# Performance work log

Measured on AMD Instinct MI355X. Metric: run time of the kernel, lower is better.

The kernel has to match this reference:

```python
"""Two layers of a hybrid diffusion / flow-matching backbone over latent tokens.

Inputs:
  x      (BATCH, SEQ, D_MODEL)     noisy latent tokens, flattened grid (row = t // GRID_W, col = t % GRID_W)
  c      (BATCH, D_MODEL)          per-sample conditioning vector (timestep + pooled condition)
  ctx    (BATCH, CTX_LEN, D_MODEL) context tokens, an un-noised prefix through the same trunk weights
  c_ctx  (D_MODEL,)                learned constant conditioning vector for context tokens
  + per-layer parameters stacked along a leading DEPTH axis.
Output:
  (BATCH, SEQ, D_MODEL) latent stream after the final RMSNorm.

Each layer: adaLN-modulated RMSNorm -> one combined input projection whose columns feed three
parallel token mixers (2-D Fourier mixing, 2-D neighbourhood attention with context keys,
chunked spatial-gating MLP) plus per-channel merge gates -> per-branch projections to D_MODEL,
sigmoid-gated sum, one output projection -> gated residual; then adaLN-modulated RMSNorm ->
gated MLP with a centred depthwise convolution -> gated residual.
"""
import jax, jax.numpy as jnp
from jax import lax
import numpy as np

D_MODEL = 2048
BATCH = 4
SEQ = 4096
DEPTH = 2

GRID_W = 64
CTX_LEN = 256
HEAD_DIM = 128
F_GROUPS = 4
F_W = F_GROUPS * HEAD_DIM
NA_HEADS = 8
NA_W = NA_HEADS * HEAD_DIM
NA_KH = 8
NA_KW = 16
C_GROUPS = 4
C_W = C_GROUPS * HEAD_DIM
CHUNK = 128
D_FF = 5632
CONV_W = 3
EPS = 1e-6
NEG_INF = -1e30

OFF_F = 0
OFF_Q = OFF_F + F_W
OFF_K = OFF_Q + NA_W
OFF_V = OFF_K + NA_W
OFF_C = OFF_V + NA_W
OFF_GATE = OFF_C + 2 * C_W
IN_W = OFF_GATE + 3 * D_MODEL


def rms_norm(x, w):
    x32 = x.astype(jnp.float32)
    y = x32 * lax.rsqrt(jnp.mean(x32 * x32, axis=-1, keepdims=True) + EPS)
    return (y * w.astype(jnp.float32)).astype(x.dtype)


def modulate(h, shift, scale):
    return h * (1 + scale) + shift


def split_proj(p):
    return (p[..., OFF_F:OFF_Q], p[..., OFF_Q:OFF_K], p[..., OFF_K:OFF_V],
            p[..., OFF_V:OFF_C], p[..., OFF_C:OFF_GATE], p[..., OFF_GATE:])


def fourier_mix(xf):
    b, n, _ = xf.shape
    xg = xf.astype(jnp.float32).reshape(b, n, F_GROUPS, HEAD_DIM)
    y = jnp.fft.fftn(xg, axes=(1, 3), norm="ortho").real
    return y.reshape(b, n, F_W).astype(xf.dtype)


def spatial_gating(z, norm_w, ws, bs):
    b, n, _ = z.shape
    z = jax.nn.gelu(z, approximate=False)
    u, v = jnp.split(z, 2, axis=-1)
    v32 = v.astype(jnp.float32).reshape(b, n, C_GROUPS, HEAD_DIM)
    v32 = (v32 - v32.mean(-1, keepdims=True)) * lax.rsqrt(v32.var(-1, keepdims=True) + EPS)
    vn = (v32.reshape(b, n, C_W) * norm_w.astype(jnp.float32)).astype(z.dtype)
    vc = vn.reshape(b, n // CHUNK, CHUNK, C_GROUPS, HEAD_DIM)
    sp = jnp.einsum('gij,bcjgd->bcigd', ws, vc) + bs.T[:, :, None]
    return u * sp.reshape(b, n, C_W)


def depthwise_conv(x, w, bias):
    n = x.shape[1]
    pad = CONV_W // 2
    xp = jnp.pad(x, ((0, 0), (pad, pad), (0, 0)))
    y = bias
    for tap in range(CONV_W):
        y = y + xp[:, tap:tap + n] * w[tap]
    return y


def conv_ffn(h, w_up, conv_w, conv_b, w_down):
    a, gv = jnp.split(h @ w_up, 2, axis=-1)
    a = depthwise_conv(a, conv_w, conv_b)
    return (jax.nn.silu(a) * gv) @ w_down


def context_attention(q, k, v):
    b, l, _ = q.shape
    qh = q.reshape(b, l, NA_HEADS, HEAD_DIM)
    kh = k.reshape(b, l, NA_HEADS, HEAD_DIM)
    vh = v.reshape(b, l, NA_HEADS, HEAD_DIM)
    s = jnp.einsum('bqhd,bkhd->bhqk', qh, kh, preferred_element_type=jnp.float32) * (HEAD_DIM ** -0.5)
    p = jax.nn.softmax(s, axis=-1).astype(v.dtype)
    return jnp.einsum('bhqk,bkhd->bqhd', p, vh).reshape(b, l, NA_W)


def neighborhood_attention(q, k, v, k_ctx, v_ctx, rpb):
    b, s, _ = q.shape
    rows = s // GRID_W
    kh = min(NA_KH, rows)
    scale = HEAD_DIM ** -0.5
    qg = q.reshape(b, rows, GRID_W, NA_HEADS, HEAD_DIM)
    kg = k.reshape(b, rows, GRID_W, NA_HEADS, HEAD_DIM)
    vg = v.reshape(b, rows, GRID_W, NA_HEADS, HEAD_DIM)
    kc = k_ctx.reshape(b, -1, NA_HEADS, HEAD_DIM)
    vc = v_ctx.reshape(b, -1, NA_HEADS, HEAD_DIM)
    cols = np.arange(GRID_W)
    c_start = np.clip(cols - NA_KW // 2, 0, GRID_W - NA_KW)
    col_in = (cols[None, :] >= c_start[:, None]) & (cols[None, :] < c_start[:, None] + NA_KW)
    dc_idx = np.clip(cols[None, :] - cols[:, None] + NA_KW - 1, 0, 2 * NA_KW - 2)

    def row_block(r):
        r_start = jnp.clip(r - kh // 2, 0, rows - kh)
        k_blk = lax.dynamic_slice_in_dim(kg, r_start, kh, axis=1)
        v_blk = lax.dynamic_slice_in_dim(vg, r_start, kh, axis=1)
        q_row = lax.dynamic_index_in_dim(qg, r, axis=1, keepdims=False)
        s_win = jnp.einsum('bqhd,bkwhd->bhqkw', q_row, k_blk,
                           preferred_element_type=jnp.float32) * scale
        dr_idx = r_start + jnp.arange(kh) - r + NA_KH - 1
        bias = rpb[:, dr_idx[None, :, None], dc_idx[:, None, :]]
        s_win = jnp.where(col_in[:, None, :], s_win + bias.astype(jnp.float32), NEG_INF)
        s_ctx = jnp.einsum('bqhd,blhd->bhql', q_row, kc,
                           preferred_element_type=jnp.float32) * scale
        scores = jnp.concatenate([s_win.reshape(b, NA_HEADS, GRID_W, kh * GRID_W), s_ctx], axis=-1)
        p = jax.nn.softmax(scores, axis=-1).astype(v.dtype)
        p_win = p[..., :kh * GRID_W].reshape(b, NA_HEADS, GRID_W, kh, GRID_W)
        p_ctx = p[..., kh * GRID_W:]
        return (jnp.einsum('bhqkw,bkwhd->bqhd', p_win, v_blk)
                + jnp.einsum('bhql,blhd->bqhd', p_ctx, vc))

    out = lax.map(row_block, jnp.arange(rows))
    return jnp.moveaxis(out, 0, 1).reshape(b, s, NA_W)


def gated_merge(f, att, z, gates, norm_w, ws, bs, w_f_out, w_na_out, w_c_out, w_o):
    a_f = fourier_mix(f) @ w_f_out
    a_na = att @ w_na_out
    a_c = spatial_gating(z, norm_w, ws, bs) @ w_c_out
    g_f, g_na, g_c = jnp.split(jax.nn.sigmoid(gates), 3, axis=-1)
    return (g_f * a_f + g_na * a_na + g_c * a_c) @ w_o


def setup_inputs(seed: int = 0) -> dict:
    key = jax.random.key(seed)
    ks = jax.random.split(key, 24)
    f32 = jnp.float32
    nrm = lambda k, shape, s: jax.random.normal(k, shape, f32) * s
    d = D_MODEL
    return {
        "x": nrm(ks[0], (BATCH, SEQ, d), 1.0),
        "c": nrm(ks[1], (BATCH, d), 1.0),
        "ctx": nrm(ks[2], (BATCH, CTX_LEN, d), 1.0),
        "c_ctx": nrm(ks[3], (d,), 1.0),
        "ada_w": nrm(ks[4], (DEPTH, d, 6 * d), 0.5 * d ** -0.5),
        "ada_b": nrm(ks[5], (DEPTH, 6 * d), 0.01),
        "norm1_w": 1.0 + nrm(ks[6], (DEPTH, d), 0.02),
        "norm2_w": 1.0 + nrm(ks[7], (DEPTH, d), 0.02),
        "w_in": nrm(ks[8], (DEPTH, d, IN_W), d ** -0.5),
        "na_rpb": nrm(ks[9], (DEPTH, NA_HEADS, 2 * NA_KH - 1, 2 * NA_KW - 1), 0.1),
        "gmlp_norm_w": 1.0 + nrm(ks[10], (DEPTH, C_W), 0.02),
        "gmlp_ws": nrm(ks[11], (DEPTH, C_GROUPS, CHUNK, CHUNK), CHUNK ** -0.5),
        "gmlp_bs": 1.0 + nrm(ks[12], (DEPTH, C_GROUPS, CHUNK), 0.02),
        "w_f_out": nrm(ks[13], (DEPTH, F_W, d), F_W ** -0.5),
        "w_na_out": nrm(ks[14], (DEPTH, NA_W, d), NA_W ** -0.5),
        "w_c_out": nrm(ks[15], (DEPTH, C_W, d), C_W ** -0.5),
        "w_o": nrm(ks[16], (DEPTH, d, d), d ** -0.5),
        "ffn_up": nrm(ks[17], (DEPTH, d, 2 * D_FF), d ** -0.5),
        "ffn_conv_w": nrm(ks[18], (DEPTH, CONV_W, D_FF), CONV_W ** -0.5),
        "ffn_conv_b": nrm(ks[19], (DEPTH, D_FF), 0.01),
        "ffn_down": nrm(ks[20], (DEPTH, D_FF, d), D_FF ** -0.5),
        "final_norm_w": 1.0 + nrm(ks[21], (d,), 0.02),
    }


def reference(x, c, ctx, c_ctx, ada_w, ada_b, norm1_w, norm2_w, w_in, na_rpb, gmlp_norm_w,
              gmlp_ws, gmlp_bs, w_f_out, w_na_out, w_c_out, w_o, ffn_up, ffn_conv_w, ffn_conv_b,
              ffn_down, final_norm_w):
    xc = ctx
    silu_c = jax.nn.silu(c)
    silu_cc = jax.nn.silu(c_ctx)
    for l in range(DEPTH):
        last = l == DEPTH - 1
        mod_lat = (silu_c @ ada_w[l] + ada_b[l])[:, None, :]
        mod_ctx = silu_cc @ ada_w[l] + ada_b[l]
        sh1, sc1, g1, sh2, sc2, g2 = jnp.split(mod_lat, 6, axis=-1)
        csh1, csc1, cg1, csh2, csc2, cg2 = jnp.split(mod_ctx, 6, axis=-1)
        mix_w = (gmlp_norm_w[l], gmlp_ws[l], gmlp_bs[l], w_f_out[l], w_na_out[l], w_c_out[l], w_o[l])
        ffn_w = (ffn_up[l], ffn_conv_w[l], ffn_conv_b[l], ffn_down[l])

        hc = modulate(rms_norm(xc, norm1_w[l]), csh1, csc1)
        if last:
            k_ctx, v_ctx = jnp.split(hc @ w_in[l][:, OFF_K:OFF_C], 2, axis=-1)
        else:
            f_c, q_c, k_ctx, v_ctx, z_c, gate_c = split_proj(hc @ w_in[l])
            att_c = context_attention(q_c, k_ctx, v_ctx)
            xc = xc + cg1 * gated_merge(f_c, att_c, z_c, gate_c, *mix_w)
            hc2 = modulate(rms_norm(xc, norm2_w[l]), csh2, csc2)
            xc = xc + cg2 * conv_ffn(hc2, *ffn_w)

        h = modulate(rms_norm(x, norm1_w[l]), sh1, sc1)
        f, q, k, v, z, gate = split_proj(h @ w_in[l])
        att = neighborhood_attention(q, k, v, k_ctx, v_ctx, na_rpb[l])
        x = x + g1 * gated_merge(f, att, z, gate, *mix_w)
        h2 = modulate(rms_norm(x, norm2_w[l]), sh2, sc2)
        x = x + g2 * conv_ffn(h2, *ffn_w)
    return rms_norm(x, final_norm_w)
```

## Files before the change

### kernel.hip

```cpp
#include <hip/hip_runtime.h>
#include <hip/hip_cooperative_groups.h>
#include <cstdio>
#include <cstdint>
namespace cg = cooperative_groups;

#define LAS __attribute__((address_space(3)))
typedef unsigned short bf16_t;
typedef short bf16x8 __attribute__((ext_vector_type(8)));
typedef float f32x4 __attribute__((ext_vector_type(4)));
typedef float f32x2 __attribute__((ext_vector_type(2)));
typedef unsigned u32x4 __attribute__((ext_vector_type(4)));
typedef unsigned u32x2 __attribute__((ext_vector_type(2)));

constexpr int DM = 2048, MLAT = 16384, MT = 17408;
constexpr int INW = 10752, DFF = 5632, UPW = 11264;
constexpr int OFF_Q = 512, OFF_K = 1536, OFF_V = 2560, OFF_C = 3584, OFF_G = 4608;
constexpr float EPS = 1e-6f;
constexpr size_t MiB = 1u << 20;
constexpr size_t WS_CTL = 0;
constexpr size_t CTL_ZERO_BYTES = 1 * MiB;
constexpr size_t WS_MODS = 4096;
constexpr size_t WS_BAR = 512 * 1024;
constexpr size_t WS_DFTD = 1 * MiB;
constexpr size_t WS_XC = 2 * MiB;
constexpr size_t WS_WIN = 10 * MiB;
constexpr size_t WS_WBR = 52 * MiB;
constexpr size_t WS_WO = 60 * MiB;
constexpr size_t WS_WUP = 68 * MiB;
constexpr size_t WS_WDN = 112 * MiB;
constexpr size_t WS_XN = 134 * MiB;
constexpr size_t WS_BIG = 202 * MiB;
constexpr size_t WS_HMID = 576 * MiB;
constexpr size_t WS_ZBUF = WS_HMID;
constexpr size_t WS_TT = WS_HMID + 32 * MiB;
constexpr size_t WS_MA = WS_HMID + 36 * MiB;
constexpr size_t WS_U = WS_HMID + 64 * MiB;
constexpr size_t WS_VT = WS_HMID + 96 * MiB;
constexpr size_t WS_DFTC = WS_HMID + 128 * MiB;
constexpr size_t WS_PQTC = WS_HMID + 132 * MiB;
constexpr size_t WS_VTC = WS_HMID + 164 * MiB;
constexpr size_t WS_TMP = WS_HMID;
constexpr size_t WS_END = 763 * MiB;
constexpr int LDS_BYTES = 147456;

#define LDS_WAIT() asm volatile("s_waitcnt lgkmcnt(0)" ::: "memory")
__device__ __forceinline__ unsigned cvt_pk_bf16(float lo, float hi) { unsigned r; asm volatile("v_cvt_pk_bf16_f32 %0, %1, %2" : "=v"(r) : "v"(lo), "v"(hi)); return r; }
__device__ __forceinline__ int fresh_lane() { unsigned z; asm volatile("v_mov_b32 %0, 0" : "=v"(z)); return (int)__builtin_amdgcn_mbcnt_hi(~0u, __builtin_amdgcn_mbcnt_lo(~0u, z)); }
__device__ __forceinline__ float bf2f(unsigned short b) { return __uint_as_float((unsigned)b << 16); }
__device__ __forceinline__ float bflo(unsigned w) { return __uint_as_float(w << 16); }
__device__ __forceinline__ float bfhi(unsigned w) { return __uint_as_float(w & 0xffff0000u); }
__device__ __forceinline__ float shx(float v, int o, int lane) { return __int_as_float(__builtin_amdgcn_ds_bpermute((lane ^ o) << 2, __float_as_int(v))); }
__device__ __forceinline__ float wave_sum(float v, int lane) {
#pragma unroll
    for (int o = 1; o < 64; o <<= 1) v += shx(v, o, lane);
    return v;
}
__device__ __forceinline__ float fsigmoid(float x) { return __builtin_amdgcn_rcpf(1.0f + __builtin_amdgcn_exp2f(-1.44269504089f * x)); }
__device__ __forceinline__ float fsilu(float x) { return x * fsigmoid(x); }
__device__ __forceinline__ f32x2 gelu_pk(f32x2 v) {
    const f32x2 av = __builtin_elementwise_abs(v), d = av * 0.2316418882f + 1.0f;
    f32x2 t; t.x = __builtin_amdgcn_rcpf(d.x); t.y = __builtin_amdgcn_rcpf(d.y);
    f32x2 q = t * 0.5307027145f + (-0.7265760135f); q = q * t + 0.7107068705f; q = q * t + (-0.142248368f); q = q * t + 0.127414796f; q = q * t;
    const f32x2 s = (v * v) * (-0.72134752044f);
    f32x2 e; e.x = __builtin_amdgcn_exp2f(s.x); e.y = __builtin_amdgcn_exp2f(s.y);
    const f32x2 m = v * (q * e), r = v - m;
    f32x2 o; o.x = v.x < 0.f ? m.x : r.x; o.y = v.y < 0.f ? m.y : r.y; return o;
}

namespace pg8 {
constexpr int BM = 256, BK = 64, HALF = 128, HTB = HALF * BK * 2, STAGE_BYTES = 8 * HTB, NXCD = 8, WGM = 8;
__host__ __device__ __forceinline__ int lds_byte(int r, int c) { const int st = (r >> 4) * 2 + (c >> 5), rr = r & 15, cc = c & 31, ob = rr * 64 + cc * 2; return st * 1024 + (ob ^ (((ob >> 9) & 1) << 5)); }
__host__ __device__ __forceinline__ void stage_rc(int b, int& R, int& C) { const int st = b / 1024, sb = b % 1024, swz = sb ^ (((sb >> 9) & 1) << 5); R = (st >> 1) * 16 + swz / 64; C = (st & 1) * 32 + (swz % 64) / 2; }
__host__ __device__ __forceinline__ int perm32(int rho) { const int n = rho >> 4, i = rho & 15; return 8 * (i >> 2) + 4 * n + (i & 3); }

struct Unit { const char* A; const char* B; int nt, pm, pn, aux; };

struct StaticOrder {
    int nM, nN, nwg, G, c;
    __device__ void init(int nM_, int nN_, int G_, int c_) { nM = nM_; nN = nN_; nwg = nM * nN; G = G_; c = c_; }
    __device__ bool next(int i, int& pm, int& pn) const {
        const long L = (long)i * G + c; if (L >= nwg) return false;
        int wgid = (int)L; { const int q = nwg / NXCD, r = nwg % NXCD, xcd = wgid % NXCD, off = wgid / NXCD; wgid = (xcd < r ? xcd * (q + 1) : r * (q + 1) + (xcd - r) * q) + off; }
        const int nig = WGM * nN, gid = wgid / nig, fm = gid * WGM, gsz = (nM - fm) < WGM ? (nM - fm) : WGM;
        pm = fm + ((wgid % nig) % gsz); pn = (wgid % nig) / gsz; return true;
    }
};

template <class Epi, class Sched>
__device__ __forceinline__ void gemm_phase(LAS unsigned char* lds, const int tid, const int lda, const int ldb, const Sched& S, const Epi& E) {
    const int wid = __builtin_amdgcn_readfirstlane(tid >> 6), lane = tid & 63, wr = wid >> 2, wc = wid & 3, fr = lane & 15, fq = lane >> 4;
    unsigned voffA[2], voffB[2];
#pragma unroll
    for (int i = 0; i < 2; ++i) { int R, C; stage_rc(tid * 16 + i * 8192, R, C); const int Rb = Epi::PERM ? ((R & ~31) + perm32(R & 31)) : R;
        voffA[i] = (unsigned)(R * lda + C) * 2u; voffB[i] = (unsigned)(Sched::brow(Rb) * ldb + C) * 2u; }
    const size_t kstep = (size_t)(BK * 2);
    const size_t hstepA = (size_t)HALF * lda * 2, hstepB = (size_t)Sched::BH * ldb * 2;
    const unsigned ldsw = (unsigned)wid * 1024u;
    const int aoff = lds_byte(wr * 64 + fr, fq * 8), boff = lds_byte(wc * 32 + fr, fq * 8);
#define PG8_SA(b, h) (((b) * 2 + (h)) * HTB)
#define PG8_SB(b, h) ((4 + (b) * 2 + (h)) * HTB)
#define PG8_STAGE(bufoff, gbase, voff) do { _Pragma("unroll") for (int _i = 0; _i < 2; ++_i) \
        __builtin_amdgcn_global_load_lds((const unsigned*)((const char*)(gbase) + (voff)[_i]), (LAS unsigned*)(lds + (bufoff) + ldsw + _i * 8192), 16, 0, 0); } while (0)
#define PG8_LDA(dst, b, h) do { _Pragma("unroll") for (int m = 0; m < 4; ++m) _Pragma("unroll") for (int k = 0; k < 2; ++k) dst[m][k] = *(const LAS bf16x8*)(lds + PG8_SA(b, h) + aoff + m * 2048 + k * 1024); } while (0)
#define PG8_LDB(dst, b, h) do { _Pragma("unroll") for (int n = 0; n < 2; ++n) _Pragma("unroll") for (int k = 0; k < 2; ++k) dst[n][k] = *(const LAS bf16x8*)(lds + PG8_SB(b, h) + boff + n * 2048 + k * 1024); } while (0)
#define PG8_MMA(ai, bj, At, Bt) do { __builtin_amdgcn_s_setprio(1); _Pragma("unroll") for (int m = 0; m < 4; ++m) _Pragma("unroll") for (int n = 0; n < 2; ++n) _Pragma("unroll") for (int k = 0; k < 2; ++k) \
        acc[ai][bj][m][n] = __builtin_amdgcn_mfma_f32_16x16x32_bf16(Bt[n][k], At[m][k], acc[ai][bj][m][n], 0, 0, 0); __builtin_amdgcn_s_setprio(0); } while (0)
#define PG8_WAIT_V(n) asm volatile("s_waitcnt vmcnt(" #n ")" ::: "memory")
#define PG8_WAIT_L(n) asm volatile("s_waitcnt lgkmcnt(" #n ")" ::: "memory")
#define PG8_BAR __builtin_amdgcn_s_barrier()
#define PG8_SCHED __builtin_amdgcn_sched_barrier(0)
    Unit cur, nxt; int ui = 0;
    if (!S.next(0, cur)) return;
    f32x4 acc[2][2][4][2];
#pragma unroll
    for (int a = 0; a < 2; ++a)
#pragma unroll
        for (int b = 0; b < 2; ++b)
#pragma unroll
            for (int m = 0; m < 4; ++m)
#pragma unroll
                for (int n = 0; n < 2; ++n) acc[a][b][m][n] = (f32x4){0.f, 0.f, 0.f, 0.f};
    bf16x8 At[4][2], B0[2][2], B1[2][2];
    const char* cA = cur.A; const char* cB = cur.B;
    {
        PG8_STAGE(PG8_SB(0, 0), cB, voffB); PG8_STAGE(PG8_SB(0, 1), cB + hstepB, voffB); PG8_STAGE(PG8_SA(0, 0), cA, voffA); PG8_STAGE(PG8_SA(0, 1), cA + hstepA, voffA);
        if (wr == 1) PG8_BAR;
// ... 502 lines not shown
    }
    __syncthreads();
}
template <bool LAT>
__device__ __forceinline__ void attn_task(bf16_t* proj, const bf16_t* vt, const float* rpb, int t, int lane, const LAS unsigned char* cl) {
    constexpr int NCH = LAT ? 16 : 8, WCH = LAT ? 8 : 0;
    const int fr = lane & 15, fq = lane >> 4;
    int b, h, r = 0, cgp = 0, qrow;
    if (LAT) { cgp = t & 3; r = (t >> 2) & 63; h = (t >> 8) & 7; b = t >> 11; qrow = b * 4096 + r * 64 + cgp * 16 + fr; }
    else { const int qg = t & 15; h = (t >> 4) & 7; b = t >> 7; qrow = MLAT + b * 256 + qg * 16 + fr; }
    bf16_t* qp = proj + (size_t)qrow * INW + OFF_Q + h * 128;
    bf16x8 qf[4];
#pragma unroll
    for (int ks = 0; ks < 4; ++ks) qf[ks] = *(const bf16x8*)(qp + ks * 32 + fq * 8);
    const int rs = r < 4 ? 0 : (r > 60 ? 56 : r - 4);
    const int cb = cgp == 0 ? 0 : (cgp == 1 ? 8 : (cgp == 2 ? 24 : 32));
    float S[NCH][8];
    const int kap = 8 * (fr >> 2) + (fr & 3);
    const bf16_t* kbase = proj + OFF_K + h * 128 + fq * 8;
    bf16x8 kf[2][8];
#define ATT_LOADK(buf, c) do { _Pragma("unroll") for (int tt = 0; tt < 2; ++tt) { \
        if ((c) < WCH) { const int krow = b * 4096 + (rs + (c)) * 64 + cb + kap + 4 * tt; const bf16_t* kp = kbase + (size_t)krow * INW; \
            _Pragma("unroll") for (int ks = 0; ks < 4; ++ks) kf[buf][tt * 4 + ks] = *(const bf16x8*)(kp + ks * 32); } \
        else { const LAS unsigned char* kp = cl + (32 * ((c) - WCH) + kap + 4 * tt) * 256; \
            _Pragma("unroll") for (int ks = 0; ks < 4; ++ks) kf[buf][tt * 4 + ks] = *(const LAS bf16x8*)(kp + (((ks * 4 + fq) ^ fr) * 16)); } } } while (0)
    ATT_LOADK(0, 0);
#pragma unroll
    for (int c = 0; c < NCH; ++c) {
        if (c + 1 < NCH) ATT_LOADK((c + 1) & 1, c + 1);
        __builtin_amdgcn_sched_barrier(0);
#pragma unroll
        for (int tt = 0; tt < 2; ++tt) {
            f32x4 acc = (f32x4){0.f, 0.f, 0.f, 0.f};
#pragma unroll
            for (int ks = 0; ks < 4; ++ks) acc = __builtin_amdgcn_mfma_f32_16x16x32_bf16(kf[c & 1][tt * 4 + ks], qf[ks], acc, 0, 0, 0);
            S[c][4 * tt + 0] = acc[0]; S[c][4 * tt + 1] = acc[1]; S[c][4 * tt + 2] = acc[2]; S[c][4 * tt + 3] = acc[3];
        }
        __builtin_amdgcn_sched_barrier(0);
    }
#undef ATT_LOADK
    if (LAT) {
        const int qc = cgp * 16 + fr; const int cs = qc < 8 ? 0 : (qc > 56 ? 48 : qc - 8);
#pragma unroll
        for (int c = 0; c < WCH; ++c) { const int dr = rs + c - r + 7; const float* rp = rpb + (h * 15 + dr) * 31;
#pragma unroll
            for (int jj = 0; jj < 8; ++jj) { const int kc = cb + 8 * fq + jj; const bool valid = (kc >= cs) && (kc < cs + 16); int dc = kc - qc + 15; dc = dc < 0 ? 0 : (dc > 30 ? 30 : dc);
                const float bias = rp[dc]; S[c][jj] = valid ? S[c][jj] + bias : -1e30f; } }
    }
    float mx = -3.0e38f;
#pragma unroll
    for (int c = 0; c < NCH; ++c)
#pragma unroll
        for (int jj = 0; jj < 8; ++jj) mx = fmaxf(mx, S[c][jj]);
    mx = fmaxf(mx, shx(mx, 16, lane)); mx = fmaxf(mx, shx(mx, 32, lane));
    float sum = 0.f; bf16x8 pf[NCH];
#pragma unroll
    for (int c = 0; c < NCH; ++c) { float p[8];
#pragma unroll
        for (int jj = 0; jj < 8; ++jj) { p[jj] = __builtin_amdgcn_exp2f((S[c][jj] - mx) * 1.44269504089f); sum += p[jj]; }
        u32x4 w; w.x = cvt_pk_bf16(p[0], p[1]); w.y = cvt_pk_bf16(p[2], p[3]); w.z = cvt_pk_bf16(p[4], p[5]); w.w = cvt_pk_bf16(p[6], p[7]); pf[c] = __builtin_bit_cast(bf16x8, w); }
    sum += shx(sum, 16, lane); sum += shx(sum, 32, lane);
    const float inv = 1.0f / sum;
    const bf16_t* vlat = vt + ((size_t)(b * 1024 + h * 128 + fr)) * 4096 + cb + 8 * fq;
    constexpr int NBH = NCH / 8, NQ = 8 * NBH;
    bf16x8 vf[2][8];
#define ATT_LOADV(buf, q) do { const int dt_ = (q) / NBH, hb_ = (q) % NBH; _Pragma("unroll") for (int i = 0; i < 8; ++i) { const int c_ = hb_ * 8 + i; \
        if (c_ < WCH) vf[buf][i] = *(const bf16x8*)(vlat + (size_t)dt_ * 16 * 4096 + (rs + c_) * 64); \
        else vf[buf][i] = *(const LAS bf16x8*)(cl + 65536 + (dt_ * 16 + fr) * 512 + ((((c_ - WCH) * 4 + fq) ^ fr) * 16)); } } while (0)
    ATT_LOADV(0, 0);
    f32x4 oacc = (f32x4){0.f, 0.f, 0.f, 0.f};
#pragma unroll
    for (int q = 0; q < NQ; ++q) {
        if (q + 1 < NQ) ATT_LOADV((q + 1) & 1, q + 1);
        __builtin_amdgcn_sched_barrier(0);
        const int dt = q / NBH, hb = q % NBH;
        if (hb == 0) oacc = (f32x4){0.f, 0.f, 0.f, 0.f};
#pragma unroll
        for (int i = 0; i < 8; ++i) oacc = __builtin_amdgcn_mfma_f32_16x16x32_bf16(vf[q & 1][i], pf[hb * 8 + i], oacc, 0, 0, 0);
        if (hb == NBH - 1) { u32x2 o; o.x = cvt_pk_bf16(oacc[0] * inv, oacc[1] * inv); o.y = cvt_pk_bf16(oacc[2] * inv, oacc[3] * inv);
            *(u32x2*)(qp + dt * 16 + 4 * fq) = o; }
        __builtin_amdgcn_sched_barrier(0);
    }
#undef ATT_LOADV
}
__device__ __forceinline__ void attn_block(bf16_t* proj, const bf16_t* vt, const bf16_t* vtc, const float* rpb, int vcu, int half, bool ctxq, LAS unsigned char* lds, int wave) {
    const int bh = vcu >> 3, b = bh >> 3, h = bh & 7, rb = vcu & 7;
    __syncthreads();
    { const int tid = wave * 64 + fresh_lane();
#pragma unroll
      for (int i = 0; i < 8; ++i) { const int idx = tid + 512 * i, key = idx >> 4, ch = idx & 15, g = (key & 3) | (((key >> 3) & 3) << 2);
          const u32x4 v = *(const u32x4*)(proj + (size_t)(MLAT + b * 256 + key) * INW + OFF_K + h * 128 + ch * 8);
          *(LAS u32x4*)(lds + key * 256 + ((ch ^ g) * 16)) = v; }
#pragma unroll
      for (int i = 0; i < 8; ++i) { const int idx = tid + 512 * i, d = idx >> 5, ch = idx & 31;
          const u32x4 v = *(const u32x4*)(vtc + (size_t)(b * 1024 + h * 128 + d) * 256 + ch * 8);
          *(LAS u32x4*)(lds + 65536 + d * 512 + ((ch ^ (d & 15)) * 16)) = v; } }
    __syncthreads();
    const int lane = fresh_lane();
    for (int round = 0; round < 2; ++round) { const int r = rb * 8 + half * 4 + round * 2 + (wave >> 2), cgp = wave & 3;
        attn_task<true>(proj, vt, rpb, ((bh * 64 + r) << 2) + cgp, lane, lds); }
    if (ctxq && wave == 0) attn_task<false>(proj, vt, rpb, bh * 16 + rb * 2 + half, lane, lds);
}
__device__ __forceinline__ void conv_items(const bf16_t* up, bf16_t* hmid, const float* cw, const float* cbias, int nrows, int gtid, int NT) {
    const int nitems = (nrows / 16) * 704;
    for (int it = gtid; it < nitems; it += NT) {
        const int cg8 = it % 704, rb = it / 704; const int row0 = rb * 16, ch = cg8 * 8;
        const int seqlen = row0 < MLAT ? 4096 : 256; const int ts = (row0 < MLAT ? row0 : row0 - MLAT) & (seqlen - 1);
        float w0[8], w1[8], w2[8], bb[8];
#pragma unroll
        for (int e = 0; e < 8; ++e) { w0[e] = cw[ch + e]; w1[e] = cw[DFF + ch + e]; w2[e] = cw[2 * DFF + ch + e]; bb[e] = cbias[ch + e]; }
        const bf16_t* ap = up + (size_t)row0 * UPW + ch; const bf16_t* gp = ap + DFF; bf16_t* hp = hmid + (size_t)row0 * DFF + ch;
        u32x4 prev = (u32x4){0u, 0u, 0u, 0u}; if (ts > 0) prev = *(const u32x4*)(ap - UPW);
        u32x4 cur = *(const u32x4*)ap;
        for (int i = 0; i < 16; ++i) {
            u32x4 nxt = (u32x4){0u, 0u, 0u, 0u}; if (i < 15 || ts + 16 < seqlen) nxt = *(const u32x4*)(ap + (size_t)(i + 1) * UPW);
            const u32x4 gw = *(const u32x4*)(gp + (size_t)i * UPW);
            float o[8];
#pragma unroll
            for (int e = 0; e < 4; ++e) {
                const float y0 = bb[2 * e] + w0[2 * e] * bflo(prev[e]) + w1[2 * e] * bflo(cur[e]) + w2[2 * e] * bflo(nxt[e]);
                const float y1 = bb[2 * e + 1] + w0[2 * e + 1] * bfhi(prev[e]) + w1[2 * e + 1] * bfhi(cur[e]) + w2[2 * e + 1] * bfhi(nxt[e]);
                o[2 * e] = fsilu(y0) * bflo(gw[e]); o[2 * e + 1] = fsilu(y1) * bfhi(gw[e]); }
            u32x4 w; w.x = cvt_pk_bf16(o[0], o[1]); w.y = cvt_pk_bf16(o[2], o[3]); w.z = cvt_pk_bf16(o[4], o[5]); w.w = cvt_pk_bf16(o[6], o[7]);
            *(u32x4*)(hp + (size_t)i * DFF) = w;
            prev = cur; cur = nxt;
        }
    }
}


#define XB_TMO      128
#define XB_XCNT(j)  (256  + 64 * (j))
#define XB_XSUB(j)  (1280 + 64 * (j))
#define XB_XGEN(j)  (2304 + 64 * (j))
#define XB_TOP      3328
#define XB_TOPGEN   3392
#define XCD_BAR_WORDS 3456
#define XB_SPIN_CAP (1u << 18)
__device__ __forceinline__ unsigned xb_ld(unsigned* p)              { return __hip_atomic_load(p, __ATOMIC_RELAXED, __HIP_MEMORY_SCOPE_AGENT); }
__device__ __forceinline__ unsigned xb_add(unsigned* p, unsigned v) { return __hip_atomic_fetch_add(p, v, __ATOMIC_RELAXED, __HIP_MEMORY_SCOPE_AGENT); }
__device__ __forceinline__ unsigned xb_xcc_id() { return (unsigned)__builtin_amdgcn_s_getreg((3 << 11) | 20) & 0xFu; }
#define XB_SPIN(cond, bar) do { unsigned _sp = 0; while (cond) { __builtin_amdgcn_s_sleep(1); \
    if ((++_sp & 255u) == 0u) { if (xb_ld(&(bar)[XB_TMO])) break; if (_sp > XB_SPIN_CAP) { atomicAdd(&(bar)[XB_TMO], 1u); break; } } } } while (0)
struct XcdBarrier { unsigned* bar; unsigned x; volatile LAS unsigned* st; };
__device__ __forceinline__ XcdBarrier xcd_barrier_post(unsigned* bar, volatile LAS unsigned* st) {
    XcdBarrier b; b.bar = bar; b.x = xb_xcc_id(); b.st = st;
    if (threadIdx.x == 0) (void)xb_add(&bar[XB_XCNT(b.x)], 1u);
    return b;
}
__device__ __forceinline__ void xcd_barrier_complete(unsigned* bar, unsigned x, unsigned& nloc, unsigned& nx) {
    const unsigned G = gridDim.x * gridDim.y * gridDim.z;
    unsigned sum, cnt, mine, sp = 0u;
    for (;;) {
        sum = 0u; cnt = 0u; mine = 0u;
#pragma unroll
        for (unsigned j = 0; j < 16; ++j) { const unsigned c = xb_ld(&bar[XB_XCNT(j)]); sum += c; cnt += (c > 0u) ? 1u : 0u; mine = (j == x) ? c : mine; }
        if (sum == G) break;
        __builtin_amdgcn_s_sleep(1);
        if ((++sp & 255u) == 0u) { if (xb_ld(&bar[XB_TMO])) break; if (sp > XB_SPIN_CAP) { atomicAdd(&bar[XB_TMO], 1u); break; } }
    }
    nloc = mine > 0u ? mine : 1u; nx = cnt > 0u ? cnt : 1u;
}
__device__ __forceinline__ void xcd_barrier(const XcdBarrier& b) {
    asm volatile("s_waitcnt vmcnt(0)" ::: "memory");
    __syncthreads();
    if (threadIdx.x == 0) {
        unsigned* bar = b.bar;
        __builtin_amdgcn_s_waitcnt(0);
        unsigned nloc = b.st[0], nx = b.st[1];
        if (nloc == 0u) { xcd_barrier_complete(bar, b.x, nloc, nx); b.st[0] = nloc; b.st[1] = nx; }
        const unsigned old = xb_add(&bar[XB_XSUB(b.x)], 1u);
        const unsigned gen = old / nloc;
        if (old + 1u == (gen + 1u) * nloc) {
            __builtin_amdgcn_fence(__ATOMIC_RELEASE, "agent");
            asm volatile("s_waitcnt vmcnt(0)" ::: "memory");
            const unsigned og = xb_add(&bar[XB_TOP], 1u);
            const unsigned tg = og / nx;
            if (og + 1u == (tg + 1u) * nx) xb_add(&bar[XB_TOPGEN], 1u);
            else XB_SPIN(xb_ld(&bar[XB_TOPGEN]) == tg, bar);
            __builtin_amdgcn_fence(__ATOMIC_ACQUIRE, "agent");
            xb_add(&bar[XB_XGEN(b.x)], 1u);
            asm volatile("s_waitcnt vmcnt(0)" ::: "memory");
        } else {
            XB_SPIN(xb_ld(&bar[XB_XGEN(b.x)]) == gen, bar);
            __builtin_amdgcn_fence(__ATOMIC_ACQUIRE, "agent");
            asm volatile("s_waitcnt vmcnt(0)" ::: "memory");
        }
    }
    __syncthreads();
}
constexpr int NPHASE = 24;
__global__ void __launch_bounds__(512, 2) mega(Args a_) {
    extern __shared__ __attribute__((aligned(16))) unsigned char lds_raw[];
    LAS unsigned char* lds = (LAS unsigned char*)lds_raw;
    cg::grid_group grid = cg::this_grid();
    const int G = gridDim.x, cu = blockIdx.x, NGW = G * 8, wave = __builtin_amdgcn_readfirstlane((int)threadIdx.x >> 6);

    volatile LAS unsigned* xst = (volatile LAS unsigned*)(lds + 143360);
    if (threadIdx.x < 4) xst[threadIdx.x] = 0u;
    __syncthreads();
    const XcdBarrier xbar = xcd_barrier_post((unsigned*)(a_.ws + WS_BAR), xst);

    const int ph_lo = a_.ph_lo, ph_hi = a_.ph_hi;
    for (int p = ph_lo; p < ph_hi; ++p) {
        if (p > ph_lo) { if (p == 1) grid.sync(); else xcd_barrier(xbar); }
#define PH_IDS const int lane = fresh_lane(); const int tid = wave * 64 + lane, gw = cu * 8 + wave; (void)tid; (void)gw; (void)lane;
        typedef const __attribute__((address_space(4))) Args KArgs;
        KArgs* ap = (KArgs*)__builtin_amdgcn_kernarg_segment_ptr(); asm volatile("" : "+s"(ap));
        KArgs& a = *ap;
        unsigned char* ws = a.ws;
        unsigned* ctl = (unsigned*)(ws + WS_CTL);
        bf16_t* PROJ = (bf16_t*)(ws + WS_BIG); bf16_t* XN = (bf16_t*)(ws + WS_XN); bf16_t* HMID = (bf16_t*)(ws + WS_HMID);
        float* XC = (float*)(ws + WS_XC); float* mods = (float*)(ws + WS_MODS);
        bf16_t* VT = (bf16_t*)(ws + WS_VT); bf16_t* VTC = (bf16_t*)(ws + WS_VTC);
        if (p == 0) { PH_IDS
            LAS float* lut = (LAS float*)(lds + 72 * 1024);
            for (int i = tid; i < 4096; i += 512) lut[i] = cospif((float)i * (1.0f / 2048.0f));
            __syncthreads();
            if (cu == 0) { bf16_t* dd = (bf16_t*)(ws + WS_DFTD);
                for (int e = tid; e < 256 * 128; e += 512) { const int row = e >> 7, d = e & 127, j = row & 127; const float ang = (float)((j * d) & 127) * (1.0f / 64.0f);
                    const float v = row < 128 ? cospif(ang) : sinpif(ang); dd[e] = (bf16_t)(cvt_pk_bf16(v, 0.f) & 0xffffu); } }
            for (int i = cu * 512 + tid; i < 1024 * DM / 4; i += G * 512) ((f32x4*)XC)[i] = ((const f32x4*)a.in[2])[i];
            mods_items(a, gw, NGW, lane);
            convert_weights(a, 0, (LAS float*)(lds + wave * 8704), gw, NGW, lane);
            dft_tables(ws, lut, gw, NGW, lane);
            continue;
        }
        if (p == NPHASE - 1) { PH_IDS final_norm(a.out, a.in[21], gw, NGW, lane); continue; }
        const int l = (p - 1) / 11, s = (p - 1) % 11;
        const float* mods_l = mods + (size_t)l * 5 * 12288;
        const float* xlat = (l == 0) ? a.in[0] : a.out; const float* xctx = (l == 0) ? a.in[2] : XC;
        const int nMall = (l == 0) ? 68 : 64;
        switch (s) {
        case 0: { PH_IDS
            if (l == 1) { LAS float* lut = (LAS float*)(lds + 72 * 1024);
                for (int i = tid; i < 4096; i += 512) lut[i] = cospif((float)i * (1.0f / 2048.0f));
                __syncthreads();
                convert_weights(a, 1, (LAS float*)(lds + wave * 8704), gw, NGW, lane);
                dft_tables(ws, lut, gw, NGW, lane); }
            norm_rows(xlat, xctx, a.in[6] + (size_t)l * DM, mods_l, 0, 2048, XN, MT, gw, NGW, lane);
        } break;
        case 1: { PH_IDS
            SchedGrid S; S.so.init(nMall, 42, G, cu); S.A = (const char*)XN; S.B = (const char*)(ws + WS_WIN); S.tsA = (size_t)256 * DM * 2; S.tsB = (size_t)256 * DM * 2; S.nt = 32;
            S.nextra = (l == 0) ? 0 : 32; S.ex_pm0 = 64; S.ex_pn0 = 6; S.ex_w = 8; S.ex_ks = 1;
            EpiInProj E{PROJ, VT, VTC};
            pg8::gemm_phase<EpiInProj, SchedGrid>(lds, tid, DM, DM, S, E);
        } break;
        case 2: { PH_IDS
            const int nun = 512 + ((l == 0) ? 32 : 0);
            for (int u = cu; u < nun; u += G) { int row0, g;
                if (u < 512) { const int b = u >> 7, ch = (u >> 2) & 31; g = u & 3; row0 = b * 4096 + ch * 128; }
                else { const int e = u - 512; const int b = e >> 3, ch = (e >> 2) & 1; g = e & 3; row0 = MLAT + b * 256 + ch * 128; }
                sgu_unit(PROJ, row0, g, a.in[10] + (size_t)l * 512, a.in[11] + ((size_t)l * 4 + g) * 128 * 128, a.in[12] + ((size_t)l * 4 + g) * 128, lds, tid); }
            __syncthreads();
            { SchedF1L S{(const char*)(ws + WS_DFTD), (const char*)PROJ, G, cu}; EpiF1L E{(bf16_t*)(ws + WS_U)};
              pg8::gemm_phase<EpiF1L, SchedF1L>(lds, wave * 64 + fresh_lane(), 128, INW, S, E); }
            if (l == 0) { SchedF1 S{(const char*)(ws + WS_DFTD), (const char*)PROJ, G, (cu + 128) % G, 16}; EpiF1 E{nullptr, (bf16_t*)(ws + WS_PQTC)};
              pg8::gemm_phase<EpiF1, SchedF1>(lds, wave * 64 + fresh_lane(), 128, INW, S, E); }
        } break;
        case 3: { PH_IDS
            { SchedFA S{(const char*)(ws + WS_MA), (const char*)(ws + WS_U), G, cu}; EpiFA E{(bf16_t*)(ws + WS_ZBUF)};
              pg8::gemm_phase<EpiFA, SchedFA>(lds, tid, 128, 128, S, E); }
            if (l == 0) { SchedF2 S{(const char*)(ws + WS_DFTC), (const char*)(ws + WS_PQTC), G, (cu + 128) % G, 8}; EpiF2 E{PROJ};
              pg8::gemm_phase<EpiF2, SchedF2>(lds, wave * 64 + fresh_lane(), 8192, 8192, S, E); }
            for (int vcu = cu; vcu < 256; vcu += G) attn_block(PROJ, VT, VTC, a.in[9] + (size_t)l * 8 * 15 * 31, vcu, 0, l == 0, lds, wave);
        } break;
        case 4: { PH_IDS
            { SchedFB S{(const char*)(ws + WS_TT), (const char*)(ws + WS_ZBUF), G, cu}; EpiFB E{PROJ};
              pg8::gemm_phase<EpiFB, SchedFB>(lds, tid, 128, 128, S, E); }
            for (int vcu = cu; vcu < 256; vcu += G) attn_block(PROJ, VT, VTC, a.in[9] + (size_t)l * 8 * 15 * 31, vcu, 1, l == 0, lds, wave);
        } break;
        case 5: { PH_IDS
            SchedBranch S; S.so.init(nMall, 8, G, cu); S.proj = (const char*)PROJ; S.wbr = (const char*)(ws + WS_WBR);
            EpiBranch E{PROJ, XN};
            pg8::gemm_phase<EpiBranch, SchedBranch>(lds, tid, INW, DM, S, E);
        } break;
        case 6: { PH_IDS
            SchedGrid S; S.so.init(64, 8, G, cu); S.A = (const char*)XN; S.B = (const char*)(ws + WS_WO); S.tsA = (size_t)256 * DM * 2; S.tsB = (size_t)256 * DM * 2; S.nt = 32;
            S.nextra = (l == 0) ? 32 * 8 : 0; S.ex_pm0 = 64; S.ex_pn0 = 0; S.ex_w = 8; S.ex_ks = 8;
            EpiResid E{xlat, XC, a.out, XC, mods_l + 4096};
            pg8::gemm_phase<EpiResid, SchedGrid>(lds, tid, DM, DM, S, E);
        } break;
        case 7: { PH_IDS
            norm_rows(a.out, XC, a.in[7] + (size_t)l * DM, mods_l, 6144, 8192, XN, nMall * 256, gw, NGW, lane);
        } break;
        case 8: { PH_IDS
            SchedGrid S; S.so.init(nMall, 44, G, cu); S.A = (const char*)XN; S.B = (const char*)(ws + WS_WUP); S.tsA = (size_t)256 * DM * 2; S.tsB = (size_t)256 * DM * 2; S.nt = 32; S.nextra = 0; S.ex_pm0 = 0; S.ex_pn0 = 0; S.ex_w = 1; S.ex_ks = 1;
            EpiUpConv E{HMID, (float*)(ws + WS_BIG), a.in[18] + (size_t)l * 3 * DFF, a.in[19] + (size_t)l * DFF};
            pg8::gemm_phase<EpiUpConv, SchedGrid>(lds, tid, DM, DM, S, E);
        } break;
        case 9: { PH_IDS
            ffn_fix_rows(HMID, (const float*)(ws + WS_BIG), a.in[18] + (size_t)l * 3 * DFF, nMall * 4, cu * 512 + tid, G * 512);
        } break;
        case 10: { PH_IDS
            SchedGrid S; S.so.init(64, 8, G, cu); S.A = (const char*)HMID; S.B = (const char*)(ws + WS_WDN); S.tsA = (size_t)256 * DFF * 2; S.tsB = (size_t)256 * DFF * 2; S.nt = 88;
            S.nextra = (l == 0) ? 32 * 4 : 0; S.ex_pm0 = 64; S.ex_pn0 = 0; S.ex_w = 8; S.ex_ks = 4;
            EpiResid E{a.out, XC, a.out, XC, mods_l + 10240};
            pg8::gemm_phase<EpiResid, SchedGrid>(lds, tid, DFF, DFF, S, E);
        } break;
        }
    }
}

extern "C" void kernel_launch(void* const* d_in, const int* in_sizes, int n_in, void* d_out, int out_size, void* d_ws, size_t ws_size, hipStream_t stream) {
    static int grid = 0;
    if (grid == 0) {
        if (n_in != 22 || ws_size < WS_END) { fprintf(stderr, "kernel_launch: unexpected n_in %d / ws_size %zu (need %zu)\n", n_in, ws_size, (size_t)WS_END); grid = -1; return; }
        int dev = 0, cus = 0, per_cu = 0;
        hipGetDevice(&dev); hipDeviceGetAttribute(&cus, hipDeviceAttributeMultiprocessorCount, dev);
        if (hipFuncSetAttribute((const void*)mega, hipFuncAttributeMaxDynamicSharedMemorySize, LDS_BYTES) != hipSuccess) { fprintf(stderr, "kernel_launch: hipFuncSetAttribute failed\n"); grid = -1; return; }
        hipOccupancyMaxActiveBlocksPerMultiprocessor(&per_cu, (const void*)mega, 512, LDS_BYTES);
        (void)hipGetLastError();
        if (per_cu < 1) fprintf(stderr, "kernel_launch: occupancy query says %d blocks/CU\n", per_cu);
        grid = cus > 0 ? cus : 256;
    }
    if (grid < 0) return;
    hipMemsetAsync((char*)d_ws + WS_CTL, 0, CTL_ZERO_BYTES, stream);
    Args a{};
    for (int i = 0; i < 22; ++i) a.in[i] = (const float*)d_in[i];
    a.out = (float*)d_out; a.ws = (unsigned char*)d_ws; a.ph_lo = 0; a.ph_hi = NPHASE;
    void* args[] = {&a};
    hipError_t e = hipLaunchCooperativeKernel((const void*)mega, dim3(grid), dim3(512), args, LDS_BYTES, stream);
    if (e != hipSuccess) fprintf(stderr, "kernel_launch: cooperative launch failed: %s (grid %d)\n", hipGetErrorString(e), grid);
}
```

Baseline: 5.522 ms.

## Stage neighbourhood K/V windows in LDS per row pair for attention

Replaces the per-task attention routine with a pass that cooperatively loads the shared latent key window and the transposed value window for two query rows into LDS, then runs QK and PV from LDS instead of per-wave global loads. Context keys and values are staged separately, and the context-query pass reuses the same routine with one active wave. LDS allocation grows to hold the larger window, which may lower occupancy or contend with other phases, and the extra block-wide syncs serialise load and compute.

```diff
diff --git a/kernel.hip b/kernel.hip
--- a/kernel.hip
+++ b/kernel.hip
@@ -41,7 +41,7 @@
 constexpr size_t WS_VTC = WS_HMID + 164 * MiB;
 constexpr size_t WS_TMP = WS_HMID;
 constexpr size_t WS_END = 763 * MiB;
-constexpr int LDS_BYTES = 147456;
+constexpr int LDS_BYTES = 163840, LDS_XST = 163840 - 64;
 
 #define LDS_WAIT() asm volatile("s_waitcnt lgkmcnt(0)" ::: "memory")
 __device__ __forceinline__ unsigned cvt_pk_bf16(float lo, float hi) { unsigned r; asm volatile("v_cvt_pk_bf16_f32 %0, %1, %2" : "=v"(r) : "v"(lo), "v"(hi)); return r; }
@@ -710,6 +710,118 @@
         __builtin_amdgcn_sched_barrier(0);
     }
 #undef ATT_LOADV
+}
+template <bool LAT>
+__device__ __forceinline__ void attn_pass(bf16_t* proj, const bf16_t* vt, const bf16_t* vtc, const float* rpb, int b, int h, int ra, LAS unsigned char* lds, int wave) {
+    constexpr int NCH = LAT ? 16 : 8, WCH = LAT ? 8 : 0;
+    const int lane = fresh_lane(), fr = lane & 15, fq = lane >> 4, tid = wave * 64 + lane;
+    const int r = LAT ? ra + (wave >> 2) : 0, cgp = LAT ? (wave & 3) : 0;
+    const int rsa = ra < 4 ? 0 : (ra > 60 ? 56 : ra - 4), rs = r < 4 ? 0 : (r > 60 ? 56 : r - 4), shw = rs - rsa;
+    const int rsb = (ra + 1) < 4 ? 0 : ((ra + 1) > 60 ? 56 : ra + 1 - 4), T = 8 + (rsb - rsa);
+    const int cb = cgp == 0 ? 0 : (cgp == 1 ? 8 : (cgp == 2 ? 24 : 32));
+    const bool active = LAT || wave == 0;
+    const int qrow = LAT ? (b * 4096 + r * 64 + cgp * 16 + fr) : (MLAT + b * 256 + ra * 16 + fr);
+    bf16_t* qp = proj + (size_t)qrow * INW + OFF_Q + h * 128;
+    bf16x8 qf[4];
+#pragma unroll
+    for (int ks = 0; ks < 4; ++ks) qf[ks] = *(const bf16x8*)(qp + ks * 32 + fq * 8);
+    const int kap = 8 * (fr >> 2) + (fr & 3);
+    float S[NCH][8];
+    if (LAT) {
+        __syncthreads();
+        { u32x4 v[18];
+#pragma unroll
+          for (int i = 0; i < 18; ++i) { const int idx = tid + 512 * i, key = idx >> 4, ch = idx & 15;
+            if (i < 2 * T) v[i] = *(const u32x4*)(proj + (size_t)(b * 4096 + rsa * 64 + key) * INW + OFF_K + h * 128 + ch * 8); }
+#pragma unroll
+          for (int i = 0; i < 18; ++i) { const int idx = tid + 512 * i, key = idx >> 4, ch = idx & 15, g = (key & 3) | (((key >> 3) & 3) << 2);
+            if (i < 2 * T) *(LAS u32x4*)(lds + key * 256 + ((ch ^ g) * 16)) = v[i]; } }
+        __syncthreads();
+        const int gw = (fr & 3) | ((((cb >> 3) + (fr >> 2)) & 3) << 2);
+#pragma unroll
+        for (int c = 0; c < WCH; ++c) {
+#pragma unroll
+            for (int tt = 0; tt < 2; ++tt) { const LAS unsigned char* kp = lds + ((c + shw) * 64 + cb + kap + 4 * tt) * 256;
+                f32x4 acc = (f32x4){0.f, 0.f, 0.f, 0.f};
+#pragma unroll
+                for (int ks = 0; ks < 4; ++ks) { const bf16x8 kf = *(const LAS bf16x8*)(kp + (((ks * 4 + fq) ^ gw) * 16)); acc = __builtin_amdgcn_mfma_f32_16x16x32_bf16(kf, qf[ks], acc, 0, 0, 0); }
+                S[c][4 * tt + 0] = acc[0]; S[c][4 * tt + 1] = acc[1]; S[c][4 * tt + 2] = acc[2]; S[c][4 * tt + 3] = acc[3]; } }
+    }
+    __syncthreads();
+    { u32x4 v[8];
+#pragma unroll
+      for (int i = 0; i < 8; ++i) { const int idx = tid + 512 * i, key = idx >> 4, ch = idx & 15; v[i] = *(const u32x4*)(proj + (size_t)(MLAT + b * 256 + key) * INW + OFF_K + h * 128 + ch * 8); }
+#pragma unroll
+      for (int i = 0; i < 8; ++i) { const int idx = tid + 512 * i, key = idx >> 4, ch = idx & 15, g = (key & 3) | (((key >> 3) & 3) << 2); *(LAS u32x4*)(lds + key * 256 + ((ch ^ g) * 16)) = v[i]; } }
+    __syncthreads();
+    float mx = -3.0e38f, sum = 0.f, inv = 0.f; bf16x8 pf[NCH];
+    if (active) {
+#pragma unroll
+        for (int c = WCH; c < NCH; ++c) {
+#pragma unroll
+            for (int tt = 0; tt < 2; ++tt) { const LAS unsigned char* kp = lds + (32 * (c - WCH) + kap + 4 * tt) * 256;
+                f32x4 acc = (f32x4){0.f, 0.f, 0.f, 0.f};
+#pragma unroll
+                for (int ks = 0; ks < 4; ++ks) { const bf16x8 kf = *(const LAS bf16x8*)(kp + (((ks * 4 + fq) ^ fr) * 16)); acc = __builtin_amdgcn_mfma_f32_16x16x32_bf16(kf, qf[ks], acc, 0, 0, 0); }
+                S[c][4 * tt + 0] = acc[0]; S[c][4 * tt + 1] = acc[1]; S[c][4 * tt + 2] = acc[2]; S[c][4 * tt + 3] = acc[3]; } }
+        if (LAT) {
+            const int qc = cgp * 16 + fr; const int cs = qc < 8 ? 0 : (qc > 56 ? 48 : qc - 8);
+#pragma unroll
+            for (int c = 0; c < WCH; ++c) { const int dr = rs + c - r + 7; const float* rp = rpb + (h * 15 + dr) * 31;
+#pragma unroll
+                for (int jj = 0; jj < 8; ++jj) { const int kc = cb + 8 * fq + jj; const bool valid = (kc >= cs) && (kc < cs + 16); int dc = kc - qc + 15; dc = dc < 0 ? 0 : (dc > 30 ? 30 : dc);
+                    const float bias = rp[dc]; S[c][jj] = valid ? S[c][jj] + bias : -1e30f; } }
+        }
+#pragma unroll
+        for (int c = 0; c < NCH; ++c)
+#pragma unroll
+            for (int jj = 0; jj < 8; ++jj) mx = fmaxf(mx, S[c][jj]);
+        mx = fmaxf(mx, shx(mx, 16, lane)); mx = fmaxf(mx, shx(mx, 32, lane));
+#pragma unroll
+        for (int c = 0; c < NCH; ++c) { float p[8];
+#pragma unroll
+            for (int jj = 0; jj < 8; ++jj) { p[jj] = __builtin_amdgcn_exp2f((S[c][jj] - mx) * 1.44269504089f); sum += p[jj]; }
+            u32x4 w; w.x = cvt_pk_bf16(p[0], p[1]); w.y = cvt_pk_bf16(p[2], p[3]); w.z = cvt_pk_bf16(p[4], p[5]); w.w = cvt_pk_bf16(p[6], p[7]); pf[c] = __builtin_bit_cast(bf16x8, w); }
+        sum += shx(sum, 16, lane); sum += shx(sum, 32, lane);
+        inv = 1.0f / sum;
+    }
+    f32x4 oacc[8];
+#pragma unroll
+    for (int dt = 0; dt < 8; ++dt) oacc[dt] = (f32x4){0.f, 0.f, 0.f, 0.f};
+    if (LAT) {
+        __syncthreads();
+        const int cpr = T * 8;
+        { u32x4 v[18];
+#pragma unroll
+          for (int i = 0; i < 18; ++i) { const int idx = tid + 512 * i, d = idx / cpr, ch = idx - d * cpr;
+            if (i < 2 * T) v[i] = *(const u32x4*)(vt + (size_t)(b * 1024 + h * 128 + d) * 4096 + rsa * 64 + ch * 8); }
+#pragma unroll
+          for (int i = 0; i < 18; ++i) { const int idx = tid + 512 * i, d = idx / cpr, ch = idx - d * cpr;
+            if (i < 2 * T) *(LAS u32x4*)(lds + d * 1152 + (((ch & ~7) | ((ch & 7) ^ ((d >> 1) & 7))) * 16)) = v[i]; } }
+        __syncthreads();
+#pragma unroll
+        for (int dt = 0; dt < 8; ++dt)
+#pragma unroll
+            for (int c = 0; c < WCH; ++c) { const int ch = (c + shw) * 8 + (cb >> 3) + fq;
+                const bf16x8 vf = *(const LAS bf16x8*)(lds + (dt * 16 + fr) * 1152 + (((ch & ~7) | ((ch & 7) ^ (fr >> 1))) * 16));
+                oacc[dt] = __builtin_amdgcn_mfma_f32_16x16x32_bf16(vf, pf[c], oacc[dt], 0, 0, 0); }
+    }
+    __syncthreads();
+    { u32x4 v[8];
+#pragma unroll
+      for (int i = 0; i < 8; ++i) { const int idx = tid + 512 * i, d = idx >> 5, ch = idx & 31; v[i] = *(const u32x4*)(vtc + (size_t)(b * 1024 + h * 128 + d) * 256 + ch * 8); }
+#pragma unroll
+      for (int i = 0; i < 8; ++i) { const int idx = tid + 512 * i, d = idx >> 5, ch = idx & 31; *(LAS u32x4*)(lds + d * 512 + ((ch ^ (d & 15)) * 16)) = v[i]; } }
+    __syncthreads();
+    if (active) {
+#pragma unroll
+        for (int dt = 0; dt < 8; ++dt) {
+#pragma unroll
+            for (int c = WCH; c < NCH; ++c) { const bf16x8 vf = *(const LAS bf16x8*)(lds + (dt * 16 + fr) * 512 + ((((c - WCH) * 4 + fq) ^ fr) * 16));
+                oacc[dt] = __builtin_amdgcn_mfma_f32_16x16x32_bf16(vf, pf[c], oacc[dt], 0, 0, 0); }
+            u32x2 o; o.x = cvt_pk_bf16(oacc[dt][0] * inv, oacc[dt][1] * inv); o.y = cvt_pk_bf16(oacc[dt][2] * inv, oacc[dt][3] * inv);
+            *(u32x2*)(qp + dt * 16 + 4 * fq) = o; }
+    }
 }
 __device__ __forceinline__ void attn_block(bf16_t* proj, const bf16_t* vt, const bf16_t* vtc, const float* rpb, int vcu, int half, bool ctxq, LAS unsigned char* lds, int wave) {
     const int bh = vcu >> 3, b = bh >> 3, h = bh & 7, rb = vcu & 7;
@@ -824,7 +936,7 @@
     cg::grid_group grid = cg::this_grid();
     const int G = gridDim.x, cu = blockIdx.x, NGW = G * 8, wave = __builtin_amdgcn_readfirstlane((int)threadIdx.x >> 6);
 
-    volatile LAS unsigned* xst = (volatile LAS unsigned*)(lds + 143360);
+    volatile LAS unsigned* xst = (volatile LAS unsigned*)(lds + LDS_XST);
     if (threadIdx.x < 4) xst[threadIdx.x] = 0u;
     __syncthreads();
     const XcdBarrier xbar = xcd_barrier_post((unsigned*)(a_.ws + WS_BAR), xst);
@@ -891,12 +1003,18 @@
               pg8::gemm_phase<EpiFA, SchedFA>(lds, tid, 128, 128, S, E); }
             if (l == 0) { SchedF2 S{(const char*)(ws + WS_DFTC), (const char*)(ws + WS_PQTC), G, (cu + 128) % G, 8}; EpiF2 E{PROJ};
               pg8::gemm_phase<EpiF2, SchedF2>(lds, wave * 64 + fresh_lane(), 8192, 8192, S, E); }
-            for (int vcu = cu; vcu < 256; vcu += G) attn_block(PROJ, VT, VTC, a.in[9] + (size_t)l * 8 * 15 * 31, vcu, 0, l == 0, lds, wave);
+            for (int vcu = cu; vcu < 256; vcu += G) { const int bh = vcu >> 3, rb = vcu & 7; const float* rpb = a.in[9] + (size_t)l * 8 * 15 * 31;
+#pragma unroll 1
+                for (int pp = 0; pp < 2; ++pp) attn_pass<true>(PROJ, VT, VTC, rpb, bh >> 3, bh & 7, rb * 8 + 0 * 4 + pp * 2, lds, wave);
+                if (l == 0) attn_pass<false>(PROJ, VT, VTC, rpb, bh >> 3, bh & 7, rb * 2 + 0, lds, wave); }
         } break;
         case 4: { PH_IDS
             { SchedFB S{(const char*)(ws + WS_TT), (const char*)(ws + WS_ZBUF), G, cu}; EpiFB E{PROJ};
               pg8::gemm_phase<EpiFB, SchedFB>(lds, tid, 128, 128, S, E); }
-            for (int vcu = cu; vcu < 256; vcu += G) attn_block(PROJ, VT, VTC, a.in[9] + (size_t)l * 8 * 15 * 31, vcu, 1, l == 0, lds, wave);
+            for (int vcu = cu; vcu < 256; vcu += G) { const int bh = vcu >> 3, rb = vcu & 7; const float* rpb = a.in[9] + (size_t)l * 8 * 15 * 31;
+#pragma unroll 1
+                for (int pp = 0; pp < 2; ++pp) attn_pass<true>(PROJ, VT, VTC, rpb, bh >> 3, bh & 7, rb * 8 + 1 * 4 + pp * 2, lds, wave);
+                if (l == 0) attn_pass<false>(PROJ, VT, VTC, rpb, bh >> 3, bh & 7, rb * 2 + 1, lds, wave); }
         } break;
         case 5: { PH_IDS
             SchedBranch S; S.so.init(nMall, 8, G, cu); S.proj = (const char*)PROJ; S.wbr = (const char*)(ws + WS_WBR);
```

Result: no change. 5.472 ms (-0.9%).
